# Optimization experiments

Measured on AMD Instinct MI355X. Metric: run time of the kernel, lower is better.

Reference implementation:

```python
"""Hybrid diffusion / flow-matching backbone layer (Hymba-style parallel head groups).

Each layer is a single adaLN-modulated mixer sub-layer. A pre-RMSNorm input (latent tokens
modulated by c, context tokens by the learned constant c_ctx) goes through ONE combined input
projection whose columns are partitioned into: attention q | k | v | attention SiLU gate |
RG-LRU input | RG-LRU SiLU gate. Two head groups run in parallel:
  A) bidirectional RG-LRU (Griffin): centred width-4 depthwise conv, block-diagonal gates,
     one scan per direction with its own gates/decay, directions summed; context is scanned
     first and each latent scan starts from that direction's final context state.
  B) grouped-query attention with per-head QK RMSNorm and 2-D axial rotary positions on latent
     tokens; latent queries attend (one softmax) to all latent keys plus all context keys, swept
     in 128-query blocks; context queries attend to context keys only.
Each branch output is RMS-normalised, multiplied by its SiLU gate, concatenated, and mapped by ONE
output projection; the result enters the residual stream through the adaLN gate.

Inputs: x (BATCH, SEQ, D_MODEL), c (BATCH, D_MODEL), ctx (BATCH, CTX_LEN, D_MODEL), c_ctx (D_MODEL,),
plus per-layer weights stacked on a leading DEPTH axis. Output: latent stream (BATCH, SEQ, D_MODEL).
"""
import jax, jax.numpy as jnp
from jax import lax

D_MODEL = 4096
BATCH = 4
SEQ = 2048
DEPTH = 1

GRID_W = 64
CTX_LEN = 256
HEAD_DIM = 128
D_ATT = D_MODEL // 2
N_Q_HEADS = D_ATT // HEAD_DIM
N_KV_HEADS = N_Q_HEADS // 4
Q_PER_KV = N_Q_HEADS // N_KV_HEADS
D_KV = N_KV_HEADS * HEAD_DIM
D_LRU = D_MODEL // 2
LRU_BLOCKS = 16
LRU_BLOCK_DIM = D_LRU // LRU_BLOCKS
CONV_WIDTH = 4
CONV_PAD = (2, 1)
LRU_C = 8.0
ROPE_THETA = 10000.0
Q_BLOCK = 128
D_MIX = D_ATT + D_LRU
D_IN = D_ATT + 2 * D_KV + D_ATT + D_LRU + D_LRU
SPLITS = (D_ATT, D_ATT + D_KV, D_ATT + 2 * D_KV, 2 * D_ATT + 2 * D_KV, 2 * D_ATT + 2 * D_KV + D_LRU)
EPS = 1e-6


def rmsnorm(x, w):
    xf = x.astype(jnp.float32)
    y = xf * lax.rsqrt(jnp.mean(xf * xf, axis=-1, keepdims=True) + EPS)
    return (y * w.astype(jnp.float32)).astype(x.dtype)


def rope_tables(n_tokens):
    rows = n_tokens // GRID_W
    row = jnp.repeat(jnp.arange(rows), GRID_W).astype(jnp.float32)
    col = jnp.tile(jnp.arange(GRID_W), rows).astype(jnp.float32)
    n_freq = HEAD_DIM // 4
    freqs = ROPE_THETA ** (-jnp.arange(n_freq, dtype=jnp.float32) / n_freq)
    ang = jnp.stack([row[:, None] * freqs, col[:, None] * freqs], axis=1)
    return jnp.cos(ang)[:, None], jnp.sin(ang)[:, None]


def apply_rope(x, cos, sin):
    B, S, H, _ = x.shape
    xr = x.astype(jnp.float32).reshape(B, S, H, 2, 2, HEAD_DIM // 4)
    x1, x2 = xr[..., 0, :], xr[..., 1, :]
    out = jnp.stack([x1 * cos - x2 * sin, x2 * cos + x1 * sin], axis=-2)
    return out.reshape(B, S, H, HEAD_DIM).astype(x.dtype)


def modulation(cvec, w_ada_l, b_ada_l):
    mod = jax.nn.silu(cvec) @ w_ada_l + b_ada_l
    return jnp.split(mod, 3, axis=-1)


def qkv_heads(q, k, v, qw, kw):
    B, T = q.shape[:2]
    q = rmsnorm(q.reshape(B, T, N_Q_HEADS, HEAD_DIM), qw)
    k = rmsnorm(k.reshape(B, T, N_KV_HEADS, HEAD_DIM), kw)
    v = v.reshape(B, T, N_KV_HEADS, HEAD_DIM)
    return q, k, v


def gqa_attend(q_blk, k, v):
    s = jnp.einsum('bqkgd,bskd->bkgqs', q_blk, k).astype(jnp.float32) * (HEAD_DIM ** -0.5)
    p = jax.nn.softmax(s, axis=-1).astype(v.dtype)
    return jnp.einsum('bkgqs,bskd->bqkgd', p, v)


def latent_attention(q, k_all, v_all):
    B, S = q.shape[:2]
    n_blk = S // Q_BLOCK
    qb = q.reshape(B, n_blk, Q_BLOCK, N_KV_HEADS, Q_PER_KV, HEAD_DIM).transpose(1, 0, 2, 3, 4, 5)
    out = lax.map(lambda q_blk: gqa_attend(q_blk, k_all, v_all), qb)
    return out.transpose(1, 0, 2, 3, 4, 5).reshape(B, S, D_ATT)


def short_conv(x, w, b):
    y = lax.conv_general_dilated(x, w[:, None, :].astype(x.dtype), window_strides=(1,),
                                 padding=[CONV_PAD], dimension_numbers=('NWC', 'WIO', 'NWC'),
                                 feature_group_count=x.shape[-1])
    return y + b.astype(x.dtype)


def rglru_coeffs(x, wa, ba, wx, bx, lam):
    xb = x.reshape(*x.shape[:-1], LRU_BLOCKS, LRU_BLOCK_DIM)
    r = jax.nn.sigmoid(jnp.einsum('btni,nij->btnj', xb, wa.astype(jnp.float32)).reshape(x.shape) + ba.astype(jnp.float32))
    i = jax.nn.sigmoid(jnp.einsum('btni,nij->btnj', xb, wx.astype(jnp.float32)).reshape(x.shape) + bx.astype(jnp.float32))
    log_a = -LRU_C * r * jax.nn.softplus(-lam.astype(jnp.float32))
    a = jnp.exp(log_a)
    mult = jnp.sqrt(-jnp.expm1(2.0 * log_a))
    return a, mult * (i * x)


def _lin_combine(e1, e2):
    a1, b1 = e1
    a2, b2 = e2
    return a1 * a2, a2 * b1 + b2


def linear_scan(a, b, reverse):
    return lax.associative_scan(_lin_combine, (a, b), axis=1, reverse=reverse)


def setup_inputs(seed: int = 0) -> dict:
    key = jax.random.key(seed)
    ks = jax.random.split(key, 20)
    f32 = jnp.float32
    nrm = lambda k, shape, s: jax.random.normal(k, shape, f32) * s
    a0 = jax.random.uniform(ks[16], (DEPTH, 2, D_LRU), f32, 0.9, 0.999)
    a_base = a0 ** (1.0 / LRU_C)
    lam = jnp.log(a_base) - jnp.log1p(-a_base)
    return {
        "x": nrm(ks[0], (BATCH, SEQ, D_MODEL), 1.0),
        "c": nrm(ks[1], (BATCH, D_MODEL), 1.0),
        "ctx": nrm(ks[2], (BATCH, CTX_LEN, D_MODEL), 1.0),
        "c_ctx": nrm(ks[3], (D_MODEL,), 1.0),
        "w_ada": nrm(ks[4], (DEPTH, D_MODEL, 3 * D_MODEL), D_MODEL ** -0.5),
        "b_ada": nrm(ks[5], (DEPTH, 3 * D_MODEL), 0.01),
        "norm_w": 1.0 + nrm(ks[6], (DEPTH, D_MODEL), 0.01),
        "w_in": nrm(ks[7], (DEPTH, D_MODEL, D_IN), D_MODEL ** -0.5),
        "q_norm_w": 1.0 + nrm(ks[8], (DEPTH, HEAD_DIM), 0.01),
        "k_norm_w": 1.0 + nrm(ks[9], (DEPTH, HEAD_DIM), 0.01),
        "conv_w": nrm(ks[10], (DEPTH, CONV_WIDTH, D_LRU), CONV_WIDTH ** -0.5),
        "conv_b": nrm(ks[11], (DEPTH, D_LRU), 0.01),
        "lru_wa": nrm(ks[12], (DEPTH, 2, LRU_BLOCKS, LRU_BLOCK_DIM, LRU_BLOCK_DIM), LRU_BLOCK_DIM ** -0.5),
        "lru_ba": nrm(ks[13], (DEPTH, 2, D_LRU), 0.01),
        "lru_wx": nrm(ks[14], (DEPTH, 2, LRU_BLOCKS, LRU_BLOCK_DIM, LRU_BLOCK_DIM), LRU_BLOCK_DIM ** -0.5),
        "lru_bx": nrm(ks[15], (DEPTH, 2, D_LRU), 0.01),
        "lru_lambda": lam,
        "out_norm_att": 1.0 + nrm(ks[17], (DEPTH, D_ATT), 0.01),
        "out_norm_lru": 1.0 + nrm(ks[18], (DEPTH, D_LRU), 0.01),
        "w_out": nrm(ks[19], (DEPTH, D_MIX, D_MODEL), D_MIX ** -0.5),
    }


def reference(x, c, ctx, c_ctx, w_ada, b_ada, norm_w, w_in, q_norm_w, k_norm_w, conv_w, conv_b,
              lru_wa, lru_ba, lru_wx, lru_bx, lru_lambda, out_norm_att, out_norm_lru, w_out):
    B, S, _ = x.shape
    C = ctx.shape[1]
    cos, sin = rope_tables(S)
    for l in range(DEPTH):
        last = l + 1 == DEPTH
        shift_x, scale_x, gate_x = modulation(c, w_ada[l], b_ada[l])
        shift_c, scale_c, gate_c = modulation(c_ctx, w_ada[l], b_ada[l])
        h_x = rmsnorm(x, norm_w[l]) * (1.0 + scale_x[:, None]) + shift_x[:, None]
        h_c = rmsnorm(ctx, norm_w[l]) * (1.0 + scale_c) + shift_c
        q_x, k_x, v_x, ga_x, xl_x, gl_x = jnp.split(h_x @ w_in[l], SPLITS, axis=-1)
        q_c, k_c, v_c, ga_c, xl_c, gl_c = jnp.split(h_c @ w_in[l], SPLITS, axis=-1)

        q_x, k_x, v_x = qkv_heads(q_x, k_x, v_x, q_norm_w[l], k_norm_w[l])
        q_c, k_c, v_c = qkv_heads(q_c, k_c, v_c, q_norm_w[l], k_norm_w[l])
        q_x = apply_rope(q_x, cos, sin)
        k_x = apply_rope(k_x, cos, sin)
        k_all = jnp.concatenate([k_x, k_c], axis=1)
        v_all = jnp.concatenate([v_x, v_c], axis=1)
        att_x = latent_attention(q_x, k_all, v_all)

        u_x = short_conv(xl_x, conv_w[l], conv_b[l]).astype(jnp.float32)
        u_c = short_conv(xl_c, conv_w[l], conv_b[l]).astype(jnp.float32)
        lru_x = jnp.zeros(u_x.shape, jnp.float32)
        lru_c = jnp.zeros(u_c.shape, jnp.float32)
        for d in range(2):
            rev = d == 1
            p = (lru_wa[l, d], lru_ba[l, d], lru_wx[l, d], lru_bx[l, d], lru_lambda[l, d])
            a_c, b_c = rglru_coeffs(u_c, *p)
            _, h_c_states = linear_scan(a_c, b_c, rev)
            h0 = h_c_states[:, 0] if rev else h_c_states[:, -1]
            a_l, b_l = rglru_coeffs(u_x, *p)
            a_cum, h_l = linear_scan(a_l, b_l, rev)
            lru_x = lru_x + h_l + a_cum * h0[:, None]
            lru_c = lru_c + h_c_states
        lru_x = lru_x.astype(x.dtype)

        mix_x = jnp.concatenate([rmsnorm(att_x, out_norm_att[l]) * jax.nn.silu(ga_x),
                                 rmsnorm(lru_x, out_norm_lru[l]) * jax.nn.silu(gl_x)], axis=-1)
        x_new = x + gate_x[:, None] * (mix_x @ w_out[l])

        if not last:
            qc = q_c.reshape(B, C, N_KV_HEADS, Q_PER_KV, HEAD_DIM)
            att_c = gqa_attend(qc, k_c, v_c).reshape(B, C, D_ATT)
            mix_c = jnp.concatenate([rmsnorm(att_c, out_norm_att[l]) * jax.nn.silu(ga_c),
                                     rmsnorm(lru_c.astype(ctx.dtype), out_norm_lru[l]) * jax.nn.silu(gl_c)], axis=-1)
            ctx = ctx + gate_c * (mix_c @ w_out[l])
        x = x_new
    return x
```

## Files before the change

### kernel.hip

```cpp
#include <hip/hip_runtime.h>
#include <hip/hip_bf16.h>
#include <hip/hip_cooperative_groups.h>
#include <cstdio>
#include <cstdint>
namespace pg8 {
#define PG8_LAS __attribute__((address_space(3)))
typedef unsigned short bf16_t;
typedef short bf16x8 __attribute__((ext_vector_type(8)));
typedef float f32x4 __attribute__((ext_vector_type(4)));
typedef unsigned u32x4 __attribute__((ext_vector_type(4)));
constexpr int BM = 256, BK = 64, HALF = 128, HTB = HALF * BK * 2  , STAGE_BYTES = 8 * HTB, NXCD = 8, WGM = 8;

__host__ __device__ __forceinline__ int lds_byte(int r, int c) { const int st = (r >> 4) * 2 + (c >> 5), rr = r & 15, cc = c & 31, ob = rr * 64 + cc * 2; return st * 1024 + (ob ^ (((ob >> 9) & 1) << 5)); }
__host__ __device__ __forceinline__ void stage_rc(int b, int& R, int& C) { const int st = b / 1024, sb = b % 1024, swz = sb ^ (((sb >> 9) & 1) << 5); R = (st >> 1) * 16 + swz / 64; C = (st & 1) * 32 + (swz % 64) / 2; }
__host__ __device__ __forceinline__ int perm32(int rho) { const int n = rho >> 4, i = rho & 15; return 8 * (i >> 2) + 4 * n + (i & 3); }

struct Unit { int pm, pn, ui; };
struct Gemm { const bf16_t* A; const bf16_t* Bt; int M, N, K; };

struct StaticOrder {
    int nM, nN, nwg, G, c;
    __host__ __device__ void init(int M, int N, int G_, int c_) { nM = M / BM; nN = N / BM; nwg = nM * nN; G = G_; c = c_; }
    __host__ __device__ bool next(int i, Unit& u) const {
        const long L = (long)i * G + c; if (L >= nwg) return false;
// ... 162 lines not shown
    PG8_WAIT_V(0);
    if constexpr (!ALIGN_EPI) { if (wr == 0) PG8_BAR; }
    PG8_BAR;
    if constexpr (Epi::AFTER_DRAIN) { E.fused(acc, cur, wr, wc, fr, fq, lds, wid, lane); S.done(cur); }
#undef PG8_SA
#undef PG8_SB
#undef PG8_STAGE
#undef PG8_LDA
#undef PG8_LDB
#undef PG8_MMA
#undef PG8_WAIT_V
#undef PG8_WAIT_L
#undef PG8_BAR
#undef PG8_SCHED
}
}
namespace att {
using bf16 = __hip_bfloat16;
constexpr int   D = 128, NW = 8, QBLK = 32, KVBLK = 64;
constexpr float SCALE = 0.088388347648318440f;
constexpr float THR = 8.f;
constexpr int SDEPTH = 2;
constexpr int LDQ = 2048, LDK = 512, LDO = 2048;
constexpr size_t SHM_V = KVBLK * D * 2, SHM_K = KVBLK * D * 2, SHM_ATTN = 5 * SHM_V + 4 * SHM_K + NW * 64 * 4;
using bf16x8 = __attribute__((ext_vector_type(8))) short;
using s16x4  = __attribute__((ext_vector_type(4))) short;
using f32x16 = __attribute__((ext_vector_type(16))) float;
using f32x8  = __attribute__((ext_vector_type(8))) float;
using u32x4  = __attribute__((ext_vector_type(4))) unsigned;
using f32x4_t = __attribute__((ext_vector_type(4))) float;
#define KSWZ(row, colB) ((row) * 256 + ((colB) ^ (((row) & 7) << 4)))
#define SBAR() __builtin_amdgcn_sched_barrier(0)
__device__ __forceinline__ int crow(int r, int hi) { return (r & 3) + 8 * (r >> 2) + 4 * hi; }
__device__ __forceinline__ unsigned cvtpk(float lo, float hi) {
  unsigned r; asm volatile("v_cvt_pk_bf16_f32 %0, %1, %2" : "=v"(r) : "v"(lo), "v"(hi)); return r;
}
template <typename TIn> struct Stage;
template <> struct Stage<bf16>  { using T = bf16x8;
  __device__ static __forceinline__ T ld8(const bf16* p) { return *reinterpret_cast<const bf16x8*>(p); }
  __device__ static __forceinline__ bf16x8 tobf(T x) { return x; } };
template <> struct Stage<float> { using T = f32x8;
  __device__ static __forceinline__ T ld8(const float* p) { return *reinterpret_cast<const f32x8*>(p); }
  __device__ static __forceinline__ bf16x8 tobf(T x) {
    u32x4 w = {cvtpk(x[0], x[1]), cvtpk(x[2], x[3]), cvtpk(x[4], x[5]), cvtpk(x[6], x[7])}; return *reinterpret_cast<bf16x8*>(&w); } };

__device__ __forceinline__ void partialSM(f32x16& p0, f32x16& p1, float& m_reg, float& mn, float& alpha) {
  constexpr float C = SCALE * 1.4426950408889634f;
// ... 33 lines not shown
template <int OFF> __device__ __forceinline__ s16x4 tr_read(int vb) {
  s16x4 r; asm volatile("ds_read_b64_tr_b16 %0, %1 offset:%2" : "=&v"(r) : "v"(vb), "i"(OFF) : "memory"); return r;
}
template <int D0> __device__ __forceinline__ void pv_one(f32x16& od, int vb, bf16x8 pa0, bf16x8 pa1, bf16x8 pa2, bf16x8 pa3) {
  const s16x4 l0 = tr_read<v_rd_off(D0, 0, 0)>(vb), h0 = tr_read<v_rd_off(D0, 0, 1)>(vb), l1 = tr_read<v_rd_off(D0, 1, 0)>(vb), h1 = tr_read<v_rd_off(D0, 1, 1)>(vb);
  const s16x4 l2 = tr_read<v_rd_off(D0, 2, 0)>(vb), h2 = tr_read<v_rd_off(D0, 2, 1)>(vb), l3 = tr_read<v_rd_off(D0, 3, 0)>(vb), h3 = tr_read<v_rd_off(D0, 3, 1)>(vb);
  asm volatile("s_waitcnt lgkmcnt(0)" ::: "memory"); SBAR();
#define PK(L, H) (bf16x8){L[0], L[1], L[2], L[3], H[0], H[1], H[2], H[3]}
  od = __builtin_amdgcn_mfma_f32_32x32x16_bf16(pa0, PK(l0, h0), od, 0, 0, 0);
  od = __builtin_amdgcn_mfma_f32_32x32x16_bf16(pa1, PK(l1, h1), od, 0, 0, 0);
  od = __builtin_amdgcn_mfma_f32_32x32x16_bf16(pa2, PK(l2, h2), od, 0, 0, 0);
  od = __builtin_amdgcn_mfma_f32_32x32x16_bf16(pa3, PK(l3, h3), od, 0, 0, 0);
#undef PK
}
__device__ __forceinline__ void pv_d0(f32x16* o, int vb, bf16x8 pa0, bf16x8 pa1, bf16x8 pa2, bf16x8 pa3) {
  pv_one<0>(o[0], vb, pa0, pa1, pa2, pa3); pv_one<1>(o[1], vb, pa0, pa1, pa2, pa3); pv_one<2>(o[2], vb, pa0, pa1, pa2, pa3); pv_one<3>(o[3], vb, pa0, pa1, pa2, pa3);
}

template <typename TQ>
__device__ __forceinline__ void attn_dense_body(const TQ* __restrict__ Qb, const bf16* __restrict__ Kh, const bf16* __restrict__ Vh,
                                                const unsigned short* __restrict__ GAb, const float* __restrict__ watt, unsigned short* __restrict__ Mb, float* __restrict__ ssq, int seq, char* lds) {
  using St = Stage<bf16>; using SQ = Stage<TQ>;
  const int tid = threadIdx.x, wid = tid >> 6, lane = tid & 63, r32 = lane & 31, hi = lane >> 5;
  bf16* V_lds = (bf16*)lds; bf16* K_lds = (bf16*)(lds + 5 * SHM_V);
  float* ws = (float*)(lds + 5 * SHM_V + 4 * SHM_K) + wid * 64; float* li_l = ws; float* al_l = ws + 32;
  float m_reg = -1e30f, l_reg = 0; f32x16 o[4] = {}; bf16x8 qr[8];
  const TQ* Qw = Qb + (long)(wid * QBLK + r32) * LDQ + hi * 8;
#pragma unroll
  for (int d0 = 0; d0 < 8; ++d0) qr[d0] = SQ::tobf(SQ::ld8(Qw + d0 * 16));
  const int sr = tid >> 4, sc = (tid & 15) * 8, vst0 = v_st(sr, sc), vst1 = v_st(32 + sr, sc);
  const int vb0 = (int)(uintptr_t)V_lds + v_rd_base(lane);
  struct { typename St::T vs0, vs1, ks0, ks1; } sr_[SDEPTH];
#define SLOAD(i, k0) do { sr_[i].vs0 = St::ld8(&Vh[(long)((k0) + sr) * LDK + sc]); sr_[i].vs1 = St::ld8(&Vh[(long)((k0) + 32 + sr) * LDK + sc]); \
    sr_[i].ks0 = St::ld8(&Kh[(long)((k0) + sr) * LDK + sc]); sr_[i].ks1 = St::ld8(&Kh[(long)((k0) + 32 + sr) * LDK + sc]); } while (0)
#define SWRITE(bv, bk, i) do { *(bf16x8*)((char*)V_lds + (bv) * (int)SHM_V + vst0) = St::tobf(sr_[i].vs0);          \
    *(bf16x8*)((char*)V_lds + (bv) * (int)SHM_V + vst1) = St::tobf(sr_[i].vs1); int kc = sc * 2;               \
    *(bf16x8*)((char*)K_lds + (bk) * (int)SHM_K + KSWZ(sr, kc)) = St::tobf(sr_[i].ks0);                       \
    *(bf16x8*)((char*)K_lds + (bk) * (int)SHM_K + KSWZ(32 + sr, kc)) = St::tobf(sr_[i].ks1); } while (0)
#define SWAIT() do { if constexpr (SDEPTH == 2) asm volatile("s_waitcnt vmcnt(4)" ::: "memory"); else asm volatile("s_waitcnt vmcnt(0)" ::: "memory"); } while (0)
#define RESC(a) do { if (__any((a) < 1.f)) { if (hi == 0) al_l[r32] = (a); asm volatile("s_waitcnt lgkmcnt(0)" ::: "memory"); \
    for (int d = 0; d < 4; ++d) for (int r = 0; r < 16; ++r) o[d][r] *= al_l[crow(r, hi)]; } } while (0)
  f32x16 pA0, pA1, pB0, pB1; float mnA, mnB, alA, alB; bf16x8 pa0, pa1, pa2, pa3; const int NT = seq / KVBLK;
  static_assert(SDEPTH == 2, "two staging slots");
  constexpr int SE = 0, SO = 1;
  SLOAD(SE, 0); asm volatile("s_waitcnt vmcnt(0)" ::: "memory"); SWRITE(0, 0, SE);
  SLOAD(SO, KVBLK); SLOAD(SE, 2 * KVBLK);
  __syncthreads();
  qkt(pA0, pA1, K_lds, qr, r32, hi); partialSM(pA0, pA1, m_reg, mnA, alA);
  SWAIT(); SWRITE(1, 1, SO); if (3 < NT) SLOAD(SO, 3 * KVBLK);
  SWAIT(); SWRITE(2, 2, SE); if (4 < NT) SLOAD(SE, 4 * KVBLK);
  __syncthreads();
  int vr = 0;
#define VNEXT(v, d) ((v) + (d) >= 5 ? (v) + (d) - 5 : (v) + (d))
  for (int j = 1; j + 1 < NT; j += 2) {
    SBAR(); qkt(pB0, pB1, (bf16*)((char*)K_lds + (j & 3) * (int)SHM_K), qr, r32, hi);
    finishSM(pA0, pA1, alA, l_reg, pa0, pa1, pa2, pa3); SBAR();
    pv_d0(o, vb0 + vr * (int)SHM_V, pa0, pa1, pa2, pa3); partialSM(pB0, pB1, m_reg, mnB, alB);
    if (j + 2 < NT) { SWAIT(); SWRITE(VNEXT(vr, 3), (j + 2) & 3, SO); }
    if (j + 4 < NT) SLOAD(SO, (j + 4) * KVBLK);
    RESC(alB); vr = VNEXT(vr, 1);
    SBAR(); qkt(pA0, pA1, (bf16*)((char*)K_lds + ((j + 1) & 3) * (int)SHM_K), qr, r32, hi);
    finishSM(pB0, pB1, alB, l_reg, pa0, pa1, pa2, pa3); SBAR();
    pv_d0(o, vb0 + vr * (int)SHM_V, pa0, pa1, pa2, pa3); partialSM(pA0, pA1, m_reg, mnA, alA);
    if (j + 3 < NT) { SWAIT(); SWRITE(VNEXT(vr, 3), (j + 3) & 3, SE); }
    if (j + 5 < NT) SLOAD(SE, (j + 5) * KVBLK);
    RESC(alA); vr = VNEXT(vr, 1); __syncthreads();
  }
  SBAR(); qkt(pB0, pB1, (bf16*)((char*)K_lds + ((NT - 1) & 3) * (int)SHM_K), qr, r32, hi);
  finishSM(pA0, pA1, alA, l_reg, pa0, pa1, pa2, pa3); SBAR();
  pv_d0(o, vb0 + vr * (int)SHM_V, pa0, pa1, pa2, pa3); partialSM(pB0, pB1, m_reg, mnB, alB);
  __syncthreads(); RESC(alB);
  finishSM(pB0, pB1, alB, l_reg, pa0, pa1, pa2, pa3); SBAR();
  pv_d0(o, vb0 + VNEXT(vr, 1) * (int)SHM_V, pa0, pa1, pa2, pa3);
#undef VNEXT
  if (hi == 0) li_l[r32] = l_reg; asm volatile("s_waitcnt lgkmcnt(0)" ::: "memory");
  float rli[16];
#pragma unroll
  for (int r = 0; r < 16; ++r) rli[r] = __builtin_amdgcn_rcpf(li_l[crow(r, hi)]);
  int lz_; asm volatile("v_mov_b32 %0, 0" : "=v"(lz_));
  const int lane_e = lane + lz_, r32e = lane_e & 31, hie = lane_e >> 5;
  __syncthreads();
  char* stg = lds + wid * 8192;
  float ss[16];
#pragma unroll
  for (int r = 0; r < 16; ++r) { float s = 0.f;
#pragma unroll
    for (int d0 = 0; d0 < 4; ++d0) { const float v = o[d0][r] * rli[r]; s += v * v;
      unsigned u = __builtin_bit_cast(unsigned, v); u = (u + 0x7fffu + ((u >> 16) & 1u)) >> 16;
      *(unsigned short*)(stg + crow(r, hie) * 256 + (d0 * 32 + r32e) * 2) = (unsigned short)u; }
    ss[r] = s; }
#pragma unroll
  for (int r = 0; r < 16; ++r) { float s = ss[r]; s += __shfl_xor(s, 1); s += __shfl_xor(s, 2); s += __shfl_xor(s, 4); s += __shfl_xor(s, 8); s += __shfl_xor(s, 16); ss[r] = s; }
  if (r32e == 0) {
#pragma unroll
    for (int r = 0; r < 16; ++r) ssq[(long)(wid * QBLK + crow(r, hie)) * 16] = ss[r]; }
  {
    asm volatile("s_waitcnt lgkmcnt(0)" ::: "memory");
// ... 58 lines not shown
__device__ __forceinline__ float wave_sum(float v) {
#pragma unroll
    for (int o = 1; o < 64; o <<= 1) v += __shfl_xor(v, o);
    return v;
}
__device__ __forceinline__ float sigmoidf_(float x) { return 1.0f / (1.0f + __expf(-x)); }
__device__ __forceinline__ float siluf_(float x) { return x / (1.0f + __expf(-x)); }

__host__ __device__ __forceinline__ int perm_row(int col) {
    if (col >= COL_V) return col;
    const int d = col & 127, a_ = d >> 6, hf = (d >> 5) & 1, fp = d & 31, wc = a_ * 2 + (fp >> 4), fq = (fp >> 2) & 3, e = fp & 3;
    return (col & ~127) + 32 * wc + 8 * fq + 4 * hf + e;
}
__device__ __forceinline__ void mod_item(const Args& a, LAS float* sc, LAS float* red, int item) {
    const int tid = threadIdx.x, cg = tid & 15, rg = tid >> 4;
    const float* W = a.in[I_WADA] + item * 64 + cg * 4;
    float acc[5][4];
#pragma unroll
    for (int r = 0; r < 5; ++r)
#pragma unroll
        for (int j = 0; j < 4; ++j) acc[r][j] = 0.f;
#pragma unroll 8
    for (int k = rg; k < D; k += 32) {
        const f32x4 w = *(const f32x4*)(W + (size_t)k * DMOD);
#pragma unroll
        for (int r = 0; r < 5; ++r) { const float s = sc[r * D + k];
            acc[r][0] += s * w[0]; acc[r][1] += s * w[1]; acc[r][2] += s * w[2]; acc[r][3] += s * w[3]; }
    }
#pragma unroll
    for (int r = 0; r < 5; ++r)
#pragma unroll
        for (int j = 0; j < 4; ++j) red[tid * 20 + r * 4 + j] = acc[r][j];
    __syncthreads();
    if (tid < 320) {
        const int r = tid >> 6, c = tid & 63, cgc = c >> 2, j = c & 3;
        float s = 0.f;
        for (int g = 0; g < 32; ++g) s += red[(g * 16 + cgc) * 20 + r * 4 + j];
        float* mod = (float*)(a.ws + WS_MOD);
        mod[r * DMOD + item * 64 + c] = s + a.in[I_BADA][item * 64 + c];
    }
    __syncthreads();
}
template <bool PERMQK, bool PROD = false> __device__ __forceinline__ void transpose_item(const float* W, int K, int N, bf16* WT, LAS float* scr, int item, int lane) {
    const int nblk = N / 32, kb = item / nblk, nb = item % nblk, k0 = 64 * kb, n0 = 32 * nb;
    if constexpr (PROD) {
        f32x4 t[8];
#pragma unroll
        for (int i = 0; i < 8; ++i) t[i] = *(const f32x4*)(W + (size_t)(k0 + 8 * i + (lane >> 3)) * N + n0 + 4 * (lane & 7));
#pragma unroll
        for (int i = 0; i < 8; ++i) { LAS float* d = scr + (8 * i + (lane >> 3)) * 33 + 4 * (lane & 7); d[0] = t[i][0]; d[1] = t[i][1]; d[2] = t[i][2]; d[3] = t[i][3]; }
    } else {
#pragma unroll 8
        for (int i = 0; i < 32; ++i) { const int kk = 2 * i + (lane >> 5); scr[kk * 33 + (lane & 31)] = W[(size_t)(k0 + kk) * N + n0 + (lane & 31)]; }
    }
    asm volatile("s_waitcnt lgkmcnt(0)" ::: "memory");
    const int c = lane & 7;
#pragma unroll
    for (int j = 0; j < 4; ++j) { const int n = (lane >> 3) + 8 * j; const LAS float* s = scr + (8 * c) * 33 + n;
        u32x4 o; o.x = pk2(s[0 * 33], s[1 * 33]); o.y = pk2(s[2 * 33], s[3 * 33]); o.z = pk2(s[4 * 33], s[5 * 33]); o.w = pk2(s[6 * 33], s[7 * 33]);
        const int nrow = PERMQK ? perm_row(n0 + n) : n0 + n;
        bf16* dp = WT + (size_t)nrow * K + k0 + 8 * c;
        if constexpr (PROD) asm volatile("global_store_dwordx4 %0, %1, off sc1\n\ts_nop 1" :: "v"(dp), "v"(o) : "memory");
        else *(u32x4*)dp = o; }
    asm volatile("s_waitcnt lgkmcnt(0)" ::: "memory");
}
constexpr int NPROD = 16;
constexpr int NEARLY = 8;
constexpr int CW_TILE = 16384;
__host__ __device__ __forceinline__ int tile_order(int j) { return (j >> 1) + 18 * (j & 1); }
__host__ __device__ __forceinline__ bool tile_is_early(int T) { const int l = T % 18; return l < NEARLY / 2; }
template <bool PROD> __device__ __forceinline__ void transpose_tile(const Args& a, LAS float* scr, int T, int wi, int nw, int lane) {
    for (int it = wi; it < 512; it += nw) { const int kb = it >> 3, j = it & 7;
        transpose_item<true, PROD>(a.in[I_WIN], D, DIN, (bf16*)(a.ws + WS_WIN), scr, kb * (DIN / 32) + 8 * T + j, lane); }
}
__device__ __forceinline__ void sincos_d(float angf, float& sn, float& cs) {
    const double x = (double)angf, hp = 1.5707963267948966192;
    const double kq = __builtin_rint(x / hp); const double r = x - kq * hp, r2 = r * r;
    double s = r * (1.0 + r2 * (-1.0 / 6 + r2 * (1.0 / 120 + r2 * (-1.0 / 5040 + r2 * (1.0 / 362880 + r2 * (-1.0 / 39916800 + r2 * (1.0 / 6227020800.0)))))));
    double c = 1.0 + r2 * (-0.5 + r2 * (1.0 / 24 + r2 * (-1.0 / 720 + r2 * (1.0 / 40320 + r2 * (-1.0 / 3628800 + r2 * (1.0 / 479001600.0 + r2 * (-1.0 / 87178291200.0)))))));
    const int q = ((int)kq) & 3;
    double so, co;
    if (q == 0) { so = s; co = c; } else if (q == 1) { so = c; co = -s; } else if (q == 2) { so = -s; co = -c; } else { so = -c; co = s; }
    sn = (float)so; cs = (float)co;
}
__device__ __forceinline__ void phase_prep(const Args& a, LAS unsigned char* lds, int bid, int nb) {
    const int tid = threadIdx.x, lane = tid & 63, wave = tid >> 6;
    if (bid == nb - 1) {
        float* ct = (float*)(a.ws + WS_ROPE); float* st = ct + 64 * 32;
        for (int i = tid; i < 64 * 32; i += NTHREADS) { const int pos = i >> 5, f = i & 31;
            const float freq = exp2f(-(float)f * (13.287712379549449f / 32.0f)); const float ang = (float)pos * freq;
// ... 11 lines not shown
    constexpr int I_IN = (D / 64) * (DIN / 32);
    if (nb == 256) {
        constexpr int NMOD = DMOD / 64;
        if (bid >= NMOD) { for (int j = 0; j < NEARLY; ++j) transpose_tile<false>(a, scr, tile_order(j), (bid - NMOD) * NWAVES + wave, (nb - NMOD) * NWAVES, lane); }
    } else { for (int it = gw; it < I_IN; it += ngw) transpose_item<true>(a.in[I_WIN], D, DIN, (bf16*)(a.ws + WS_WIN), scr, it, lane); }
}
__device__ __forceinline__ void producer_phase(const Args& a, LAS unsigned char* lds, int pidx) {
    const int lane = threadIdx.x & 63, wave = threadIdx.x >> 6;
    LAS float* scr = (LAS float*)(lds + wave * 16384);
    unsigned* cnt = (unsigned*)(a.ws + WS_CTL) + CW_TILE;
    for (int j = NEARLY; j < 36; ++j) { const int T = tile_order(j);
        transpose_tile<true>(a, scr, T, pidx * NWAVES + wave, NPROD * NWAVES, lane);
        asm volatile("s_waitcnt vmcnt(0)" ::: "memory");
        if (lane == 0) __hip_atomic_fetch_add(cnt + T * 16, 1u, __ATOMIC_RELAXED, __HIP_MEMORY_SCOPE_AGENT); }
    constexpr int I_OUT = (DMIX / 64) * (D / 32);
    for (int it = pidx * NWAVES + wave; it < I_OUT; it += NPROD * NWAVES) transpose_item<false, true>(a.in[I_WOUT], DMIX, D, (bf16*)(a.ws + WS_WOUT), scr, it, lane);
}
__device__ __forceinline__ void wout_transpose(const Args& a, LAS unsigned char* lds, int idx, int n) {
    const int lane = threadIdx.x & 63, wave = threadIdx.x >> 6;
    LAS float* scr = (LAS float*)(lds + wave * 16384);
    constexpr int I_OUT = (DMIX / 64) * (D / 32);
    for (int it = idx * NWAVES + wave; it < I_OUT; it += n * NWAVES) transpose_item<false>(a.in[I_WOUT], DMIX, D, (bf16*)(a.ws + WS_WOUT), scr, it, lane);
}
__device__ __forceinline__ void phase_norm(const Args& a, int bid, int nb) {
    const int tid = threadIdx.x, lane = tid & 63, wave = tid >> 6;
    const float* mod = (const float*)(a.ws + WS_MOD); bf16* H = (bf16*)(a.ws + WS_H); const float* nw = a.in[I_NORMW];
    for (int row = bid * NWAVES + wave; row < MT; row += nb * NWAVES) {
        const float* src = row < MX ? a.in[I_X] + (size_t)row * D : a.in[I_CTX] + (size_t)(row - MX) * D;
        const int bsel = row < MX ? row / S : 4;
        const float* shift = mod + bsel * DMOD; const float* scale = shift + D;
        f32x4 v[16]; float s = 0.f;
#pragma unroll
        for (int j = 0; j < 16; ++j) { v[j] = *(const f32x4*)(src + 4 * (lane + 64 * j)); s += (v[j][0] * v[j][0] + v[j][1] * v[j][1]) + (v[j][2] * v[j][2] + v[j][3] * v[j][3]); }
        s = wave_sum(s);
        const float rstd = 1.0f / sqrtf(s * (1.0f / D) + EPS);
#pragma unroll
        for (int j = 0; j < 16; ++j) { const int c = 4 * (lane + 64 * j);
            const f32x4 w = *(const f32x4*)(nw + c), sc = *(const f32x4*)(scale + c), sh = *(const f32x4*)(shift + c);
            f32x4 h;
#pragma unroll
            for (int e = 0; e < 4; ++e) h[e] = (v[j][e] * rstd * w[e]) * (1.0f + sc[e]) + sh[e];
            u32x2 o; o.x = pk2(h[0], h[1]); o.y = pk2(h[2], h[3]);
            *(u32x2*)(H + (size_t)row * D + c) = o; }
    }
}
__device__ __forceinline__ void phase_qkprep(const Args& a, int bid, int nb) {
    const int tid = threadIdx.x, lane = tid & 63, wave = tid >> 6;
    const bf16* P = (const bf16*)(a.ws + WS_P); bf16* Qb = (bf16*)(a.ws + WS_Q); bf16* Kb = (bf16*)(a.ws + WS_K); bf16* Vb = (bf16*)(a.ws + WS_V);
    const float* ct = (const float*)(a.ws + WS_ROPE); const float* st = ct + 64 * 32;
    const int hsel = lane >> 5, f = lane & 31;
    for (int idx = bid * NWAVES + wave; idx < MT * 20; idx += nb * NWAVES) {
        const int row = idx / 20, hh = idx % 20; const bool isx = row < MX;
        if (hh < NQH && !isx) continue;
        const bf16* src = P + (size_t)row * DIN + (hh < NQH ? COL_Q + hh * HD : COL_K + (hh - NQH) * HD);
        float x1 = bf2f(src[hsel * 64 + f]), x2 = bf2f(src[hsel * 64 + 32 + f]);
        const float ss = wave_sum(x1 * x1 + x2 * x2);
        const float rstd = 1.0f / sqrtf(ss * (1.0f / HD) + EPS);
        const float* w = hh < NQH ? a.in[I_QNW] : a.in[I_KNW];
        x1 = x1 * rstd * w[hsel * 64 + f]; x2 = x2 * rstd * w[hsel * 64 + 32 + f];
        int bb, tok;
        if (isx) { bb = row / S; const int t = row % S; tok = t; const int pos = hsel == 0 ? t / 64 : t % 64;
            const float cs = ct[pos * 32 + f], sn = st[pos * 32 + f];
            const float o1 = x1 * cs - x2 * sn, o2 = x2 * cs + x1 * sn; x1 = o1; x2 = o2; }
        else { bb = (row - MX) / C; tok = S + (row - MX) % C; }
        bf16* dst = hh < NQH ? Qb + (size_t)row * DATT + hh * HD : Kb + ((size_t)bb * SKV + tok) * DKV + (hh - NQH) * HD;
        dst[hsel * 64 + f] = (bf16)f2bf(x1); dst[hsel * 64 + 32 + f] = (bf16)f2bf(x2);
    }
// ... 175 lines not shown
                          const unsigned pk = pg8::cvt_pk_bf16(hv[0], hv[1]);
                          *(LAS bf16*)(lds + LRU_OUT + s * 128 + (16 * cgq + c16) * 2) = (bf16)(pk & 0xffffu); *(LAS bf16*)(lds + LRU_OUT + (s + 1) * 128 + (16 * cgq + c16) * 2) = (bf16)(pk >> 16); }
              } }
        }
        __syncthreads(); { u32x4 PT[2], GT[2]; LRU_MERGE_LOAD(17); LRU_MERGE_STORE(17); }
        asm volatile("s_waitcnt vmcnt(0)" ::: "memory");
        __syncthreads();
        { LAS unsigned* flag = (LAS unsigned*)(lds + LRU_XCH);
          if (tid == 0) {
              const unsigned old_ = __hip_atomic_fetch_add((unsigned*)(a.ws + WS_CTL) + CW_LRU + ((b * NBLK + n) * 2 + hc) * 16, 1u, __ATOMIC_RELAXED, __HIP_MEMORY_SCOPE_AGENT);
              if (old_ == 1u) { __builtin_amdgcn_fence(__ATOMIC_ACQUIRE, "agent"); asm volatile("s_waitcnt vmcnt(0)" ::: "memory"); }
              *flag = old_; }
          __syncthreads();
          if (*flag == 1u) { int tq = tid; asm volatile("" : "+v"(tq)); lru_merge_slice<4>(a, b, n, hc, tq, 7 * 128, 4); } }
#undef LRU_LOAD
#undef LRU_RAWPUT
#undef LRU_COPYOUT
#undef LRU_MERGE_LOAD
#undef LRU_MERGE_STORE
#undef LRU_BAR
    }
}
struct InProjOrder {
    pg8::StaticOrder so; int G, c; const unsigned* ready; int need;
    __device__ void init(int G_, int c_, const unsigned* ready_, int need_) { so.init(MX, DIN, G_, c_); G = G_; c = c_; ready = ready_; need = need_; }
    __device__ bool next(int i, pg8::Unit& u) const {
        const int L = i * G + c;
        if (L < 1152) return so.next(i, u);
        if (L >= 1200) return false;
        const int idx = L - 1152, j = idx >> 2; u.pm = 32 + (idx & 3); u.pn = j < 4 ? 8 + j : 16 + j; u.ui = i; return true;
    }
    __device__ __forceinline__ void a_ready(const pg8::Unit& u) const {
        if (need == 0) return;
        if (threadIdx.x < 64 && !tile_is_early(u.pn)) {
            unsigned polls = 0;
            while ((unsigned)__builtin_amdgcn_readfirstlane(__hip_atomic_load(ready + 16 * u.pn, __ATOMIC_RELAXED, __HIP_MEMORY_SCOPE_AGENT)) < (unsigned)need) { if (++polls > (1u << 22)) break; __builtin_amdgcn_s_sleep(2); }
            __builtin_amdgcn_fence(__ATOMIC_ACQUIRE, "agent");
            asm volatile("s_waitcnt vmcnt(0)" ::: "memory");
        }
        asm volatile("" ::: "memory"); __builtin_amdgcn_s_barrier(); asm volatile("" ::: "memory");
    }
    __device__ __forceinline__ void done(const pg8::Unit&) const {}
};
struct EpiInProj {
    static constexpr bool PERM = true, AFTER_DRAIN = false, MIDSCALE = false;
    bf16 *Qb, *Kb, *Vb, *GA, *XL, *GL; const float *qnw, *knw, *ct, *st; LAS float* xs;
    __device__ __forceinline__ static u32x4 pack8(const f32x4& v0, const f32x4& v1) {
        u32x4 w; w.x = pg8::cvt_pk_bf16(v0[0], v0[1]); w.y = pg8::cvt_pk_bf16(v0[2], v0[3]); w.z = pg8::cvt_pk_bf16(v1[0], v1[1]); w.w = pg8::cvt_pk_bf16(v1[2], v1[3]); return w; }
    __device__ __forceinline__ void operator()(const f32x4 (&acc)[2][2][4][2], const pg8::Unit& u, int wr, int wc, int fr, int fq) const {
        const int pn = u.pn, pm = u.pm; const bool isx = pm < 32;
        const int colw = wc * 32 + 8 * fq;
        const size_t kvrow0 = isx ? (size_t)(pm >> 3) * SKV + (size_t)(pm & 7) * 256 : (size_t)(pm - 32) * SKV + S;
        if (pn < 10) {
            const bool isq = pn < 8;
#pragma unroll
            for (int ai = 0; ai < 2; ++ai)
#pragma unroll
                for (int bj = 0; bj < 2; ++bj)
#pragma unroll
// ... 117 lines not shown
            __builtin_amdgcn_fence(__ATOMIC_ACQUIRE, "agent");
            asm volatile("s_waitcnt vmcnt(0)" ::: "memory");
        }
    }
    __syncthreads();
}

constexpr int NPHASE = 6;
__global__ void __launch_bounds__(NTHREADS, 2) mk_fwd(Args a) {
    extern __shared__ __attribute__((aligned(16))) unsigned char lds[];
    const int bid = blockIdx.x, nb = gridDim.x;
    const int lo = a.ph_lo, hi = a.ph_hi;
#define IN(k) (lo <= (k) && (k) < hi)
#if MK_ONE_LAUNCH
    volatile LAS unsigned* MISC = (volatile LAS unsigned*)((LAS unsigned char*)lds + MISC_OFF);
    if (threadIdx.x < 64) MISC[threadIdx.x] = 0u;
    __syncthreads();
    const XcdBarrier bar = xcd_barrier_post((unsigned*)(a.ws + WS_CTL) + CW_BAR, MISC + 8);
#define SEAM(k) do { if (IN(k) && IN((k) + 1)) xcd_barrier(bar); } while (0)
#else
#define SEAM(k) do { } while (0)
#endif
    if (IN(0)) { phase_prep(a, (LAS unsigned char*)lds, bid, nb); } SEAM(0);
    if (IN(1)) { phase_norm(a, bid, nb); } SEAM(1);
    if (IN(2)) {
        const bool split = (nb == 256);
        if (split && bid >= nb - NPROD) producer_phase(a, (LAS unsigned char*)lds, bid - (nb - NPROD));
        else {
        pg8::Gemm g{(const pg8::bf16_t*)(a.ws + WS_H), (const pg8::bf16_t*)(a.ws + WS_WIN), MT, DIN, D}; InProjOrder So;
        So.init(split ? nb - NPROD : nb, bid, (const unsigned*)(a.ws + WS_CTL) + CW_TILE, split ? NPROD * NWAVES : 0);
        const float* ctp = (const float*)(a.ws + WS_ROPE);
        EpiInProj E{(bf16*)(a.ws + WS_Q), (bf16*)(a.ws + WS_K), (bf16*)(a.ws + WS_V), (bf16*)(a.ws + WS_GA), (bf16*)(a.ws + WS_XL), (bf16*)(a.ws + WS_GL),
                    a.in[I_QNW], a.in[I_KNW], ctp, ctp + 64 * 32, (LAS float*)((LAS unsigned char*)lds + XS_OFF)};
        pg8::gemm_phase<EpiInProj, InProjOrder, true, true>((PG8_LAS unsigned char*)lds, g, So, E);
        if (!split) { const int rem = 1200 % nb; if (rem == 0) wout_transpose(a, (LAS unsigned char*)lds, bid, nb); else if (bid >= rem) wout_transpose(a, (LAS unsigned char*)lds, bid - rem, nb - rem); }
        }
    } SEAM(2);
    const int vb = (nb % 8 == 0) ? (bid % 8) * (nb / 8) + bid / 8 : bid;
    if (IN(3)) { phase_lru(a, (LAS unsigned char*)lds, vb, nb); __syncthreads(); }
    if (IN(4)) { phase_attn(a, (char*)lds, vb, nb); } SEAM(4);
    if (IN(5)) {
        pg8::Gemm g{(const pg8::bf16_t*)(a.ws + WS_MIX), (const pg8::bf16_t*)(a.ws + WS_WOUT), MX, D, DMIX}; pg8::StaticOrder So; So.init(MX, D, nb, bid);
        { LAS float* ftab = (LAS float*)((LAS unsigned char*)lds + XS_OFF); const float* SSQA = (const float*)(a.ws + WS_SSQA); const float* SSQL = (const float*)(a.ws + WS_SSQL);
          const int t_ = threadIdx.x, r_ = t_ & 255, part = t_ >> 8;
#pragma unroll 1
          for (int i = 0; i < 4; ++i) { pg8::Unit u; if (!So.next(i, u)) break; const size_t row = (size_t)u.pm * 256 + r_; float s = 0.f;
              if (part == 0) {
#pragma unroll
                  for (int j = 0; j < 4; ++j) { const f32x4 q = *(const f32x4*)(SSQA + row * 16 + 4 * j); s += (q[0] + q[1]) + (q[2] + q[3]); }
                  ftab[(i * 256 + r_) * 2] = 1.0f / sqrtf(s * (1.0f / DATT) + EPS); }
              else {
#pragma unroll
                  for (int j = 0; j < 8; ++j) { const f32x4 q = *(const f32x4*)(SSQL + row * 32 + 4 * j); s += (q[0] + q[1]) + (q[2] + q[3]); }
// ... 43 lines not shown
```

Baseline: 1.157 ms.

## Stream norm rows into in-proj via per-row-block counters, shrink attention LDS ring

```diff
diff --git a/kernel.hip b/kernel.hip
--- a/kernel.hip
+++ b/kernel.hip
@@ -208,7 +208,7 @@
 constexpr float THR = 8.f;
 constexpr int SDEPTH = 2;
 constexpr int LDQ = 2048, LDK = 512, LDO = 2048;
-constexpr size_t SHM_V = KVBLK * D * 2, SHM_K = KVBLK * D * 2, SHM_ATTN = 5 * SHM_V + 4 * SHM_K + NW * 64 * 4;
+constexpr size_t SHM_V = KVBLK * D * 2, SHM_K = KVBLK * D * 2, SHM_ATTN = 3 * SHM_V + 3 * SHM_K + NW * 64 * 4;
 using bf16x8 = __attribute__((ext_vector_type(8))) short;
 using s16x4  = __attribute__((ext_vector_type(4))) short;
 using f32x16 = __attribute__((ext_vector_type(16))) float;
@@ -288,8 +288,8 @@
                                                 const unsigned short* __restrict__ GAb, const float* __restrict__ watt, unsigned short* __restrict__ Mb, float* __restrict__ ssq, int seq, char* lds) {
   using St = Stage<bf16>; using SQ = Stage<TQ>;
   const int tid = threadIdx.x, wid = tid >> 6, lane = tid & 63, r32 = lane & 31, hi = lane >> 5;
-  bf16* V_lds = (bf16*)lds; bf16* K_lds = (bf16*)(lds + 5 * SHM_V);
-  float* ws = (float*)(lds + 5 * SHM_V + 4 * SHM_K) + wid * 64; float* li_l = ws; float* al_l = ws + 32;
+  bf16* V_lds = (bf16*)lds; bf16* K_lds = (bf16*)(lds + 3 * SHM_V);
+  float* ws = (float*)(lds + 3 * SHM_V + 3 * SHM_K) + wid * 64; float* li_l = ws; float* al_l = ws + 32;
   float m_reg = -1e30f, l_reg = 0; f32x16 o[4] = {}; bf16x8 qr[8];
   const TQ* Qw = Qb + (long)(wid * QBLK + r32) * LDQ + hi * 8;
 #pragma unroll
@@ -299,46 +299,42 @@
   struct { typename St::T vs0, vs1, ks0, ks1; } sr_[SDEPTH];
 #define SLOAD(i, k0) do { sr_[i].vs0 = St::ld8(&Vh[(long)((k0) + sr) * LDK + sc]); sr_[i].vs1 = St::ld8(&Vh[(long)((k0) + 32 + sr) * LDK + sc]); \
     sr_[i].ks0 = St::ld8(&Kh[(long)((k0) + sr) * LDK + sc]); sr_[i].ks1 = St::ld8(&Kh[(long)((k0) + 32 + sr) * LDK + sc]); } while (0)
-#define SWRITE(bv, bk, i) do { *(bf16x8*)((char*)V_lds + (bv) * (int)SHM_V + vst0) = St::tobf(sr_[i].vs0);          \
-    *(bf16x8*)((char*)V_lds + (bv) * (int)SHM_V + vst1) = St::tobf(sr_[i].vs1); int kc = sc * 2;               \
-    *(bf16x8*)((char*)K_lds + (bk) * (int)SHM_K + KSWZ(sr, kc)) = St::tobf(sr_[i].ks0);                       \
-    *(bf16x8*)((char*)K_lds + (bk) * (int)SHM_K + KSWZ(32 + sr, kc)) = St::tobf(sr_[i].ks1); } while (0)
+#define SWRITE(b, i) do { *(bf16x8*)((char*)V_lds + (b) * SHM_V + vst0) = St::tobf(sr_[i].vs0);          \
+    *(bf16x8*)((char*)V_lds + (b) * SHM_V + vst1) = St::tobf(sr_[i].vs1); int kc = sc * 2;               \
+    *(bf16x8*)((char*)K_lds + (b) * SHM_K + KSWZ(sr, kc)) = St::tobf(sr_[i].ks0);                       \
+    *(bf16x8*)((char*)K_lds + (b) * SHM_K + KSWZ(32 + sr, kc)) = St::tobf(sr_[i].ks1); } while (0)
 #define SWAIT() do { if constexpr (SDEPTH == 2) asm volatile("s_waitcnt vmcnt(4)" ::: "memory"); else asm volatile("s_waitcnt vmcnt(0)" ::: "memory"); } while (0)
 #define RESC(a) do { if (__any((a) < 1.f)) { if (hi == 0) al_l[r32] = (a); asm volatile("s_waitcnt lgkmcnt(0)" ::: "memory"); \
     for (int d = 0; d < 4; ++d) for (int r = 0; r < 16; ++r) o[d][r] *= al_l[crow(r, hi)]; } } while (0)
   f32x16 pA0, pA1, pB0, pB1; float mnA, mnB, alA, alB; bf16x8 pa0, pa1, pa2, pa3; const int NT = seq / KVBLK;
-  static_assert(SDEPTH == 2, "two staging slots");
-  constexpr int SE = 0, SO = 1;
-  SLOAD(SE, 0); asm volatile("s_waitcnt vmcnt(0)" ::: "memory"); SWRITE(0, 0, SE);
-  SLOAD(SO, KVBLK); SLOAD(SE, 2 * KVBLK);
-  __syncthreads();
+  constexpr int SE = 0, SO = SDEPTH - 1;
+  SLOAD(SE, 0); asm volatile("s_waitcnt vmcnt(0)" ::: "memory"); SWRITE(0, SE); __syncthreads();
   qkt(pA0, pA1, K_lds, qr, r32, hi); partialSM(pA0, pA1, m_reg, mnA, alA);
-  SWAIT(); SWRITE(1, 1, SO); if (3 < NT) SLOAD(SO, 3 * KVBLK);
-  SWAIT(); SWRITE(2, 2, SE); if (4 < NT) SLOAD(SE, 4 * KVBLK);
-  __syncthreads();
-  int vr = 0;
-#define VNEXT(v, d) ((v) + (d) >= 5 ? (v) + (d) - 5 : (v) + (d))
+  SLOAD(SO, KVBLK); if constexpr (SDEPTH == 2) { if (2 < NT) SLOAD(SE, 2 * KVBLK); }
+  SWAIT(); SWRITE(1, SO); __syncthreads();
+  int bp = 0, bq = 1, bw = 2;
+#define ROT3() do { const int t_ = bp; bp = bq; bq = bw; bw = t_; } while (0)
   for (int j = 1; j + 1 < NT; j += 2) {
-    SBAR(); qkt(pB0, pB1, (bf16*)((char*)K_lds + (j & 3) * (int)SHM_K), qr, r32, hi);
+    SBAR(); qkt(pB0, pB1, (bf16*)((char*)K_lds + bq * (int)SHM_K), qr, r32, hi);
     finishSM(pA0, pA1, alA, l_reg, pa0, pa1, pa2, pa3); SBAR();
-    pv_d0(o, vb0 + vr * (int)SHM_V, pa0, pa1, pa2, pa3); partialSM(pB0, pB1, m_reg, mnB, alB);
-    if (j + 2 < NT) { SWAIT(); SWRITE(VNEXT(vr, 3), (j + 2) & 3, SO); }
-    if (j + 4 < NT) SLOAD(SO, (j + 4) * KVBLK);
-    RESC(alB); vr = VNEXT(vr, 1);
-    SBAR(); qkt(pA0, pA1, (bf16*)((char*)K_lds + ((j + 1) & 3) * (int)SHM_K), qr, r32, hi);
+    SLOAD(SO, (j + SDEPTH) * KVBLK); SBAR();
+    pv_d0(o, vb0 + bp * (int)SHM_V, pa0, pa1, pa2, pa3); partialSM(pB0, pB1, m_reg, mnB, alB);
+    SWAIT(); SWRITE(bw, SE);
+    RESC(alB); __syncthreads(); ROT3();
+    SBAR(); qkt(pA0, pA1, (bf16*)((char*)K_lds + bq * (int)SHM_K), qr, r32, hi);
     finishSM(pB0, pB1, alB, l_reg, pa0, pa1, pa2, pa3); SBAR();
-    pv_d0(o, vb0 + vr * (int)SHM_V, pa0, pa1, pa2, pa3); partialSM(pA0, pA1, m_reg, mnA, alA);
-    if (j + 3 < NT) { SWAIT(); SWRITE(VNEXT(vr, 3), (j + 3) & 3, SE); }
-    if (j + 5 < NT) SLOAD(SE, (j + 5) * KVBLK);
-    RESC(alA); vr = VNEXT(vr, 1); __syncthreads();
+    if (SDEPTH == 1 || j + 3 < NT) SLOAD(SE, (j + 1 + SDEPTH) * KVBLK); SBAR();
+    pv_d0(o, vb0 + bp * (int)SHM_V, pa0, pa1, pa2, pa3); partialSM(pA0, pA1, m_reg, mnA, alA);
+    SWAIT(); SWRITE(bw, SO);
+    RESC(alA); __syncthreads(); ROT3();
   }
-  SBAR(); qkt(pB0, pB1, (bf16*)((char*)K_lds + ((NT - 1) & 3) * (int)SHM_K), qr, r32, hi);
+  SBAR(); qkt(pB0, pB1, (bf16*)((char*)K_lds + bq * (int)SHM_K), qr, r32, hi);
   finishSM(pA0, pA1, alA, l_reg, pa0, pa1, pa2, pa3); SBAR();
-  pv_d0(o, vb0 + vr * (int)SHM_V, pa0, pa1, pa2, pa3); partialSM(pB0, pB1, m_reg, mnB, alB);
+  pv_d0(o, vb0 + bp * (int)SHM_V, pa0, pa1, pa2, pa3); partialSM(pB0, pB1, m_reg, mnB, alB);
   __syncthreads(); RESC(alB);
   finishSM(pB0, pB1, alB, l_reg, pa0, pa1, pa2, pa3); SBAR();
-  pv_d0(o, vb0 + VNEXT(vr, 1) * (int)SHM_V, pa0, pa1, pa2, pa3);
-#undef VNEXT
+  pv_d0(o, vb0 + bq * (int)SHM_V, pa0, pa1, pa2, pa3);
+#undef ROT3
   if (hi == 0) li_l[r32] = l_reg; asm volatile("s_waitcnt lgkmcnt(0)" ::: "memory");
   float rli[16];
 #pragma unroll
@@ -443,7 +439,7 @@
         for (int j = 0; j < 4; ++j) acc[r][j] = 0.f;
 #pragma unroll 8
     for (int k = rg; k < D; k += 32) {
-        const f32x4 w = *(const f32x4*)(W + (size_t)k * DMOD);
+        const f32x4 w = __builtin_nontemporal_load((const f32x4*)(W + (size_t)k * DMOD));
 #pragma unroll
         for (int r = 0; r < 5; ++r) { const float s = sc[r * D + k];
             acc[r][0] += s * w[0]; acc[r][1] += s * w[1]; acc[r][2] += s * w[2]; acc[r][3] += s * w[3]; }
@@ -486,7 +482,7 @@
     asm volatile("s_waitcnt lgkmcnt(0)" ::: "memory");
 }
 constexpr int NPROD = 16;
-constexpr int NEARLY = 8;
+constexpr int NEARLY = 12;
 constexpr int CW_TILE = 16384;
 __host__ __device__ __forceinline__ int tile_order(int j) { return (j >> 1) + 18 * (j & 1); }
 __host__ __device__ __forceinline__ bool tile_is_early(int T) { const int l = T % 18; return l < NEARLY / 2; }
@@ -544,10 +540,37 @@
     constexpr int I_OUT = (DMIX / 64) * (D / 32);
     for (int it = idx * NWAVES + wave; it < I_OUT; it += n * NWAVES) transpose_item<false>(a.in[I_WOUT], DMIX, D, (bf16*)(a.ws + WS_WOUT), scr, it, lane);
 }
-__device__ __forceinline__ void phase_norm(const Args& a, int bid, int nb) {
+constexpr int CW_ROWS = CW_TILE + 16 * 40;
+__device__ __forceinline__ void phase_norm(const Args& a, LAS unsigned char* lds, int bid, int nb, bool flow) {
     const int tid = threadIdx.x, lane = tid & 63, wave = tid >> 6;
     const float* mod = (const float*)(a.ws + WS_MOD); bf16* H = (bf16*)(a.ws + WS_H); const float* nw = a.in[I_NORMW];
-    for (int row = bid * NWAVES + wave; row < MT; row += nb * NWAVES) {
+    unsigned* rcnt = (unsigned*)(a.ws + WS_CTL) + CW_ROWS; int prev_pm = -1;
+    const bool even = (nb * NWAVES * 4 == MX) && (nb * (NWAVES / 2) == MC);
+    if (even) {
+        const int row = MX + bid * (NWAVES / 2) + (wave >> 1), hf = wave & 1;
+        const float* src = a.in[I_CTX] + (size_t)(row - MX) * D + hf * (D / 2);
+        const float* shift = mod + 4 * DMOD + hf * (D / 2); const float* scale = shift + D; const float* nwh = nw + hf * (D / 2);
+        f32x4 v[8]; float s = 0.f;
+#pragma unroll
+        for (int j = 0; j < 8; ++j) { v[j] = *(const f32x4*)(src + 4 * (lane + 64 * j)); s += (v[j][0] * v[j][0] + v[j][1] * v[j][1]) + (v[j][2] * v[j][2] + v[j][3] * v[j][3]); }
+        s = wave_sum(s);
+        LAS float* red = (LAS float*)lds;
+        if (lane == 0) red[wave] = s;
+        __syncthreads();
+        s = red[wave] + red[wave ^ 1];
+        const float rstd = 1.0f / sqrtf(s * (1.0f / D) + EPS);
+#pragma unroll
+        for (int j = 0; j < 8; ++j) { const int c = 4 * (lane + 64 * j);
+            const f32x4 w = *(const f32x4*)(nwh + c), sc = *(const f32x4*)(scale + c), sh = *(const f32x4*)(shift + c);
+            f32x4 h;
+#pragma unroll
+            for (int e = 0; e < 4; ++e) h[e] = (v[j][e] * rstd * w[e]) * (1.0f + sc[e]) + sh[e];
+            u32x2 o; o.x = pk2(h[0], h[1]); o.y = pk2(h[2], h[3]);
+            if (flow) asm volatile("global_store_dwordx2 %0, %1, off sc1\n\ts_nop 1" :: "v"(H + (size_t)row * D + hf * (D / 2) + c), "v"(o) : "memory");
+            else *(u32x2*)(H + (size_t)row * D + hf * (D / 2) + c) = o; }
+        prev_pm = row >> 8;
+    }
+    for (int row = bid * NWAVES + wave; row < (even ? MX : MT); row += nb * NWAVES) {
         const float* src = row < MX ? a.in[I_X] + (size_t)row * D : a.in[I_CTX] + (size_t)(row - MX) * D;
         const int bsel = row < MX ? row / S : 4;
         const float* shift = mod + bsel * DMOD; const float* scale = shift + D;
@@ -555,6 +578,8 @@
 #pragma unroll
         for (int j = 0; j < 16; ++j) { v[j] = *(const f32x4*)(src + 4 * (lane + 64 * j)); s += (v[j][0] * v[j][0] + v[j][1] * v[j][1]) + (v[j][2] * v[j][2] + v[j][3] * v[j][3]); }
         s = wave_sum(s);
+        if (flow && prev_pm >= 0) { asm volatile("s_waitcnt vmcnt(0)" ::: "memory");
+            if (lane == 0) __hip_atomic_fetch_add(rcnt + 16 * prev_pm, 1u, __ATOMIC_RELAXED, __HIP_MEMORY_SCOPE_AGENT); }
         const float rstd = 1.0f / sqrtf(s * (1.0f / D) + EPS);
 #pragma unroll
         for (int j = 0; j < 16; ++j) { const int c = 4 * (lane + 64 * j);
@@ -563,8 +588,12 @@
 #pragma unroll
             for (int e = 0; e < 4; ++e) h[e] = (v[j][e] * rstd * w[e]) * (1.0f + sc[e]) + sh[e];
             u32x2 o; o.x = pk2(h[0], h[1]); o.y = pk2(h[2], h[3]);
-            *(u32x2*)(H + (size_t)row * D + c) = o; }
-    }
+            if (flow) asm volatile("global_store_dwordx2 %0, %1, off sc1\n\ts_nop 1" :: "v"(H + (size_t)row * D + c), "v"(o) : "memory");
+            else *(u32x2*)(H + (size_t)row * D + c) = o; }
+        prev_pm = row >> 8;
+    }
+    if (flow && prev_pm >= 0) { asm volatile("s_waitcnt vmcnt(0)" ::: "memory");
+        if (lane == 0) __hip_atomic_fetch_add(rcnt + 16 * prev_pm, 1u, __ATOMIC_RELAXED, __HIP_MEMORY_SCOPE_AGENT); }
 }
 __device__ __forceinline__ void phase_qkprep(const Args& a, int bid, int nb) {
     const int tid = threadIdx.x, lane = tid & 63, wave = tid >> 6;
@@ -786,8 +815,8 @@
     }
 }
 struct InProjOrder {
-    pg8::StaticOrder so; int G, c; const unsigned* ready; int need;
-    __device__ void init(int G_, int c_, const unsigned* ready_, int need_) { so.init(MX, DIN, G_, c_); G = G_; c = c_; ready = ready_; need = need_; }
+    pg8::StaticOrder so; int G, c; const unsigned* ready; int need; bool flow;
+    __device__ void init(int G_, int c_, const unsigned* ready_, int need_, bool flow_) { so.init(MX, DIN, G_, c_); G = G_; c = c_; ready = ready_; need = need_; flow = flow_; }
     __device__ bool next(int i, pg8::Unit& u) const {
         const int L = i * G + c;
         if (L < 1152) return so.next(i, u);
@@ -795,10 +824,15 @@
         const int idx = L - 1152, j = idx >> 2; u.pm = 32 + (idx & 3); u.pn = j < 4 ? 8 + j : 16 + j; u.ui = i; return true;
     }
     __device__ __forceinline__ void a_ready(const pg8::Unit& u) const {
-        if (need == 0) return;
-        if (threadIdx.x < 64 && !tile_is_early(u.pn)) {
+        if (need == 0 && !flow) return;
+        const unsigned wantT = (need != 0 && !tile_is_early(u.pn)) ? (unsigned)need : 0u, wantR = flow ? (u.pm >= MX / 256 ? 512u : 256u) : 0u;
+        if (threadIdx.x < 64 && (wantT | wantR) != 0u) {
+            const int lane = threadIdx.x;
+            const unsigned* p = ready + (lane == 0 ? 16 * u.pn : 16 * (40 + u.pm));
+            const unsigned want = lane == 0 ? wantT : (lane == 1 ? wantR : 0u);
             unsigned polls = 0;
-            while ((unsigned)__builtin_amdgcn_readfirstlane(__hip_atomic_load(ready + 16 * u.pn, __ATOMIC_RELAXED, __HIP_MEMORY_SCOPE_AGENT)) < (unsigned)need) { if (++polls > (1u << 22)) break; __builtin_amdgcn_s_sleep(2); }
+            for (;;) { const unsigned v = lane < 2 ? __hip_atomic_load(p, __ATOMIC_RELAXED, __HIP_MEMORY_SCOPE_AGENT) : 0xffffffffu;
+                if (__all(v >= want) || ++polls > (1u << 22)) break; __builtin_amdgcn_s_sleep(2); }
             __builtin_amdgcn_fence(__ATOMIC_ACQUIRE, "agent");
             asm volatile("s_waitcnt vmcnt(0)" ::: "memory");
         }
@@ -962,13 +996,14 @@
 #define SEAM(k) do { } while (0)
 #endif
     if (IN(0)) { phase_prep(a, (LAS unsigned char*)lds, bid, nb); } SEAM(0);
-    if (IN(1)) { phase_norm(a, bid, nb); } SEAM(1);
+    const bool flow = MK_ONE_LAUNCH && nb == 256 && IN(1) && IN(2);
+    if (IN(1)) { phase_norm(a, (LAS unsigned char*)lds, bid, nb, flow); } if (!flow) SEAM(1);
     if (IN(2)) {
         const bool split = (nb == 256);
         if (split && bid >= nb - NPROD) producer_phase(a, (LAS unsigned char*)lds, bid - (nb - NPROD));
         else {
         pg8::Gemm g{(const pg8::bf16_t*)(a.ws + WS_H), (const pg8::bf16_t*)(a.ws + WS_WIN), MT, DIN, D}; InProjOrder So;
-        So.init(split ? nb - NPROD : nb, bid, (const unsigned*)(a.ws + WS_CTL) + CW_TILE, split ? NPROD * NWAVES : 0);
+        So.init(split ? nb - NPROD : nb, bid, (const unsigned*)(a.ws + WS_CTL) + CW_TILE, split ? NPROD * NWAVES : 0, flow);
         const float* ctp = (const float*)(a.ws + WS_ROPE);
         EpiInProj E{(bf16*)(a.ws + WS_Q), (bf16*)(a.ws + WS_K), (bf16*)(a.ws + WS_V), (bf16*)(a.ws + WS_GA), (bf16*)(a.ws + WS_XL), (bf16*)(a.ws + WS_GL),
                     a.in[I_QNW], a.in[I_KNW], ctp, ctp + 64 * 32, (LAS float*)((LAS unsigned char*)lds + XS_OFF)};
```

After: 1.137 ms. About the same (-1.7%).
